# Performance work log

Measured on AMD Instinct MI355X. Metric: run time of the kernel, lower is better.

Reference implementation:

```python
"""Hybrid diffusion / flow-matching backbone: 4 layers of a parallel-branch trunk.

Each layer: adaLN-modulated RMSNorm -> ONE combined input projection whose columns are
partitioned into (a) differential-attention heads (2-D axial rotary on latent tokens) and
(b) chunked spatial-gating MLP groups (gMLP style, 128-position chunks, bidirectional),
plus two per-channel sigmoid branch gates. Each branch is projected to D_MODEL, the branches
are merged by the sigmoid gates, then one output projection; gated residual add.
Then adaLN-modulated RMSNorm -> SwiGLU FFN -> gated residual add.
Context tokens are an un-noised prefix through the same weights, modulated by c_ctx,
reading only context; latent queries attend to all latent keys plus all context keys
in one softmax per map.

Inputs: x (BATCH, SEQ, D_MODEL), c (BATCH, D_MODEL), ctx (BATCH, CTX_LEN, D_MODEL),
c_ctx (D_MODEL,), per-layer parameters stacked on a leading DEPTH axis.
Output: (BATCH, SEQ, D_MODEL) latent stream after the final RMSNorm.
"""
import math
import jax, jax.numpy as jnp
from jax import lax

D_MODEL = 1024
BATCH = 16
SEQ = 2048
DEPTH = 4

CTX_LEN = 256
GRID_W = 64
ATTN_HEADS = 4
QK_DIM = 64
V_DIM = 2 * QK_DIM
ATTN_WIDTH = ATTN_HEADS * V_DIM
QK_WIDTH = ATTN_HEADS * 2 * QK_DIM
CHUNK = 128
SG_GROUPS = 4
SG_GROUP_DIM = 128
SG_WIDTH = SG_GROUPS * SG_GROUP_DIM
D_FF = ((8 * D_MODEL // 3 + 255) // 256) * 256
Q_BLOCK = 128
ROPE_THETA = 10000.0
EPS = 1e-6

K_OFF = 0
V_OFF = K_OFF + QK_WIDTH
Q_OFF = V_OFF + ATTN_WIDTH
U_OFF = Q_OFF + QK_WIDTH
SGV_OFF = U_OFF + SG_WIDTH
GATE_OFF = SGV_OFF + SG_WIDTH
IN_WIDTH = GATE_OFF + 2 * D_MODEL


def rms_norm(x, g):
    xf = x.astype(jnp.float32)
    y = xf * lax.rsqrt(jnp.mean(xf * xf, axis=-1, keepdims=True) + EPS)
    return (y * g.astype(jnp.float32)).astype(x.dtype)


def layer_norm(x, g):
    xf = x.astype(jnp.float32)
    mu = jnp.mean(xf, axis=-1, keepdims=True)
    var = jnp.mean(jnp.square(xf - mu), axis=-1, keepdims=True)
    return ((xf - mu) * lax.rsqrt(var + EPS) * g.astype(jnp.float32)).astype(x.dtype)


def modulate(h, shift, scale):
    return h * (1 + scale) + shift


def axial_rope_tables(n_tokens, dtype):
    rows = n_tokens // GRID_W
    row = jnp.broadcast_to(jnp.arange(rows)[:, None], (rows, GRID_W)).reshape(-1).astype(jnp.float32)
    col = jnp.broadcast_to(jnp.arange(GRID_W)[None, :], (rows, GRID_W)).reshape(-1).astype(jnp.float32)
    half = QK_DIM // 2
    inv = 1.0 / (ROPE_THETA ** (jnp.arange(0, half, 2, dtype=jnp.float32) / half))
    ang_r = row[:, None] * inv[None, :]
    ang_c = col[:, None] * inv[None, :]
    return (jnp.cos(ang_r).astype(dtype), jnp.sin(ang_r).astype(dtype),
            jnp.cos(ang_c).astype(dtype), jnp.sin(ang_c).astype(dtype))


def rotate(x, cos, sin):
    x1, x2 = jnp.split(x, 2, axis=-1)
    return jnp.concatenate([x1 * cos - x2 * sin, x2 * cos + x1 * sin], axis=-1)


def apply_rope2d(x, tables):
    cr, sr, cc, sc = [t[None, :, None, None, :] for t in tables]
    half = QK_DIM // 2
    return jnp.concatenate([rotate(x[..., :half], cr, sr), rotate(x[..., half:], cc, sc)], axis=-1)


def diff_softmax_attend(q, k, v, lam):
    s = jnp.einsum('bqhmd,bkhmd->bhmqk', q, k).astype(jnp.float32) * (QK_DIM ** -0.5)
    p = jax.nn.softmax(s, axis=-1)
    p = p[:, :, 0] - lam * p[:, :, 1]
    return jnp.einsum('bhqk,bkhd->bqhd', p.astype(v.dtype), v)


def latent_diff_attention(q, k_all, v_all, lam):
    B, S = q.shape[0], q.shape[1]
    nb = S // Q_BLOCK
    qb = q.reshape(B, nb, Q_BLOCK, ATTN_HEADS, 2, QK_DIM).swapaxes(0, 1)
    out = lax.map(lambda blk: diff_softmax_attend(blk, k_all, v_all, lam), qb)
    return out.swapaxes(0, 1).reshape(B, S, ATTN_HEADS, V_DIM)


def diff_head_out(o, subln_g, lam_init):
    B, T = o.shape[0], o.shape[1]
    return (rms_norm(o, subln_g) * (1.0 - lam_init)).reshape(B, T, ATTN_WIDTH)


def spatial_gating(u, v, norm_g, w_s, b_s):
    B, T = v.shape[0], v.shape[1]
    vc = layer_norm(v, norm_g).reshape(B, T // CHUNK, CHUNK, SG_GROUPS, SG_GROUP_DIM)
    mixed = jnp.einsum('gpq,bnqgd->bnpgd', w_s, vc) + b_s.T[None, None, :, :, None]
    return u * mixed.reshape(B, T, SG_WIDTH)


def merge_branches(attn, sg, gates, w_a, w_sg, w_o):
    ga, gb = jnp.split(jax.nn.sigmoid(gates), 2, axis=-1)
    return (ga * (attn @ w_a) + gb * (sg @ w_sg)) @ w_o


def swiglu(h, w_in, w_out):
    a, b = jnp.split(h @ w_in, 2, axis=-1)
    return (jax.nn.silu(a) * b) @ w_out


def qk_heads(p):
    return p.reshape(p.shape[0], p.shape[1], ATTN_HEADS, 2, QK_DIM)


def v_heads(p):
    return p.reshape(p.shape[0], p.shape[1], ATTN_HEADS, V_DIM)


def setup_inputs(seed: int = 0) -> dict:
    key = jax.random.key(seed)
    ks = jax.random.split(key, 24)
    f32 = jnp.float32
    nrm = lambda k, shape, s: jax.random.normal(k, shape, f32) * s
    return {
        'x': nrm(ks[0], (BATCH, SEQ, D_MODEL), 1.0),
        'c': nrm(ks[1], (BATCH, D_MODEL), 1.0),
        'ctx': nrm(ks[2], (BATCH, CTX_LEN, D_MODEL), 1.0),
        'c_ctx': nrm(ks[3], (D_MODEL,), 1.0),
        'ada_w': nrm(ks[4], (DEPTH, D_MODEL, 6 * D_MODEL), 0.5 * D_MODEL ** -0.5),
        'ada_b': nrm(ks[5], (DEPTH, 6 * D_MODEL), 0.02),
        'norm1_g': 1.0 + nrm(ks[6], (DEPTH, D_MODEL), 0.02),
        'w_in': nrm(ks[7], (DEPTH, D_MODEL, IN_WIDTH), D_MODEL ** -0.5),
        'lambda_q1': nrm(ks[8], (DEPTH, QK_DIM), 0.1),
        'lambda_k1': nrm(ks[9], (DEPTH, QK_DIM), 0.1),
        'lambda_q2': nrm(ks[10], (DEPTH, QK_DIM), 0.1),
        'lambda_k2': nrm(ks[11], (DEPTH, QK_DIM), 0.1),
        'subln_g': 1.0 + nrm(ks[12], (DEPTH, V_DIM), 0.02),
        'sg_norm_g': 1.0 + nrm(ks[13], (DEPTH, SG_WIDTH), 0.02),
        'sg_w': nrm(ks[14], (DEPTH, SG_GROUPS, CHUNK, CHUNK), CHUNK ** -0.5),
        'sg_b': 1.0 + nrm(ks[15], (DEPTH, SG_GROUPS, CHUNK), 0.01),
        'w_branch_attn': nrm(ks[16], (DEPTH, ATTN_WIDTH, D_MODEL), ATTN_WIDTH ** -0.5),
        'w_branch_sg': nrm(ks[17], (DEPTH, SG_WIDTH, D_MODEL), SG_WIDTH ** -0.5),
        'w_out': nrm(ks[18], (DEPTH, D_MODEL, D_MODEL), D_MODEL ** -0.5),
        'norm2_g': 1.0 + nrm(ks[19], (DEPTH, D_MODEL), 0.02),
        'w_ffn_in': nrm(ks[20], (DEPTH, D_MODEL, 2 * D_FF), D_MODEL ** -0.5),
        'w_ffn_out': nrm(ks[21], (DEPTH, D_FF, D_MODEL), D_FF ** -0.5),
        'final_g': 1.0 + nrm(ks[22], (D_MODEL,), 0.02),
    }


def reference(x, c, ctx, c_ctx, ada_w, ada_b, norm1_g, w_in, lambda_q1, lambda_k1,
              lambda_q2, lambda_k2, subln_g, sg_norm_g, sg_w, sg_b, w_branch_attn,
              w_branch_sg, w_out, norm2_g, w_ffn_in, w_ffn_out, final_g):
    S = x.shape[1]
    tables = axial_rope_tables(S, x.dtype)
    silu_c = jax.nn.silu(c)
    silu_cc = jax.nn.silu(c_ctx)
    x_l, x_c = x, ctx
    for i in range(DEPTH):
        last = i == DEPTH - 1
        mod_l = (silu_c @ ada_w[i] + ada_b[i])[:, None, :]
        mod_c = silu_cc @ ada_w[i] + ada_b[i]
        sh1_l, sc1_l, g1_l, sh2_l, sc2_l, g2_l = jnp.split(mod_l, 6, axis=-1)
        sh1_c, sc1_c, g1_c, sh2_c, sc2_c, g2_c = jnp.split(mod_c, 6, axis=-1)
        lam_init = 0.8 - 0.6 * math.exp(-0.3 * i)
        lam = (jnp.exp(jnp.sum(lambda_q1[i].astype(jnp.float32) * lambda_k1[i].astype(jnp.float32)))
               - jnp.exp(jnp.sum(lambda_q2[i].astype(jnp.float32) * lambda_k2[i].astype(jnp.float32)))
               + lam_init)

        h_l = modulate(rms_norm(x_l, norm1_g[i]), sh1_l, sc1_l)
        h_c = modulate(rms_norm(x_c, norm1_g[i]), sh1_c, sc1_c)
        p_l = h_l @ w_in[i]
        p_c = h_c @ (w_in[i][:, :Q_OFF] if last else w_in[i])

        k_c = qk_heads(p_c[..., K_OFF:V_OFF])
        v_c = v_heads(p_c[..., V_OFF:Q_OFF])
        k_l = apply_rope2d(qk_heads(p_l[..., K_OFF:V_OFF]), tables)
        v_l = v_heads(p_l[..., V_OFF:Q_OFF])
        q_l = apply_rope2d(qk_heads(p_l[..., Q_OFF:U_OFF]), tables)
        k_all = jnp.concatenate([k_c, k_l], axis=1)
        v_all = jnp.concatenate([v_c, v_l], axis=1)

        attn_l = diff_head_out(latent_diff_attention(q_l, k_all, v_all, lam), subln_g[i], lam_init)
        sg_l = spatial_gating(jax.nn.gelu(p_l[..., U_OFF:SGV_OFF]), jax.nn.gelu(p_l[..., SGV_OFF:GATE_OFF]),
                              sg_norm_g[i], sg_w[i], sg_b[i])
        mix_l = merge_branches(attn_l, sg_l, p_l[..., GATE_OFF:], w_branch_attn[i], w_branch_sg[i], w_out[i])
        x_l = x_l + g1_l * mix_l

        if not last:
            q_c = qk_heads(p_c[..., Q_OFF:U_OFF])
            attn_c = diff_head_out(diff_softmax_attend(q_c, k_c, v_c, lam), subln_g[i], lam_init)
            sg_c = spatial_gating(jax.nn.gelu(p_c[..., U_OFF:SGV_OFF]), jax.nn.gelu(p_c[..., SGV_OFF:GATE_OFF]),
                                  sg_norm_g[i], sg_w[i], sg_b[i])
            mix_c = merge_branches(attn_c, sg_c, p_c[..., GATE_OFF:], w_branch_attn[i], w_branch_sg[i], w_out[i])
            x_c = x_c + g1_c * mix_c

        f_l = swiglu(modulate(rms_norm(x_l, norm2_g[i]), sh2_l, sc2_l), w_ffn_in[i], w_ffn_out[i])
        x_l = x_l + g2_l * f_l
        if not last:
            f_c = swiglu(modulate(rms_norm(x_c, norm2_g[i]), sh2_c, sc2_c), w_ffn_in[i], w_ffn_out[i])
            x_c = x_c + g2_c * f_c

    return rms_norm(x_l, final_g)
```

## Files before the change

kernel.hip:

```cpp
#include <hip/hip_runtime.h>
#include <hip/hip_cooperative_groups.h>
#include <cstdio>
#include <cstdint>
#include <cmath>
namespace cg = cooperative_groups;
#ifndef COOP
#define COOP 1
#endif
#ifndef DUP_GEMM
#define DUP_GEMM 0
#endif
#ifndef DUP_ATTN
#define DUP_ATTN 0
#endif
namespace pg8 {
#define PG8_LAS __attribute__((address_space(3)))
typedef unsigned short bf16_t;
typedef short bf16x8 __attribute__((ext_vector_type(8)));
typedef float f32x4 __attribute__((ext_vector_type(4)));
typedef unsigned u32x4 __attribute__((ext_vector_type(4)));
constexpr int BM = 256, BK = 64, HALF = 128, HTB = HALF * BK * 2  , STAGE_BYTES = 8 * HTB, NXCD = 8, WGM = 8;

__host__ __device__ __forceinline__ int lds_byte(int r, int c) { const int st = (r >> 4) * 2 + (c >> 5), rr = r & 15, cc = c & 31, ob = rr * 64 + cc * 2; return st * 1024 + (ob ^ (((ob >> 9) & 1) << 5)); }
__host__ __device__ __forceinline__ void stage_rc(int b, int& R, int& C) { const int st = b / 1024, sb = b % 1024, swz = sb ^ (((sb >> 9) & 1) << 5); R = (st >> 1) * 16 + swz / 64; C = (st & 1) * 32 + (swz % 64) / 2; }
// ... 255 lines not shown
    __device__ __forceinline__ void operator()(const f32x4 (&acc)[2][2][4][2], const Unit& u, int wr, int wc, int fr, int fq) const {
        const int row0 = u.pm * 256; const bool latent = row0 < RL;
        const float* gp = gate + (size_t)(latent ? (row0 >> 11) : 16) * 6144;
        const float* bp = latent ? base_l + (size_t)row0 * DM : base_c + (size_t)(row0 - RL) * DM;
        float* op = latent ? out_l + (size_t)row0 * DM : out_c + (size_t)(row0 - RL) * DM;
        const int col0 = u.pn * 256 + wc * 32 + 4 * fq;
        f32x4 gv[2][2];
#pragma unroll
        for (int bj = 0; bj < 2; ++bj)
#pragma unroll
            for (int n = 0; n < 2; ++n) gv[bj][n] = *(const f32x4*)(gp + col0 + bj * 128 + n * 16);
#pragma unroll
        for (int ai = 0; ai < 2; ++ai)
#pragma unroll
            for (int m = 0; m < 4; ++m) { const size_t off = (size_t)(wr * 64 + fr + ai * 128 + m * 16) * DM + col0;
#pragma unroll
                for (int bj = 0; bj < 2; ++bj)
#pragma unroll
                    for (int n = 0; n < 2; ++n) { const f32x4 b = *(const f32x4*)(bp + off + bj * 128 + n * 16); *(f32x4*)(op + off + bj * 128 + n * 16) = b + gv[bj][n] * acc[ai][bj][m][n]; } }
    }
};
struct EpiFfn1 {
    static constexpr bool PERM = true, AFTER_DRAIN = false;
    bf16_t* act;
    __device__ __forceinline__ void operator()(const f32x4 (&acc)[2][2][4][2], const Unit& u, int wr, int wc, int fr, int fq) const {
        const int rbase = u.pm * 256 + wr * 64 + fr, col0 = u.pn * 128 + wc * 32 + 8 * fq;
#pragma unroll
        for (int ai = 0; ai < 2; ++ai)
#pragma unroll
            for (int m = 0; m < 4; ++m) { const f32x4 a0 = acc[ai][0][m][0], a1 = acc[ai][0][m][1], b0 = acc[ai][1][m][0], b1 = acc[ai][1][m][1]; float y[8];
#pragma unroll
                for (int j = 0; j < 4; ++j) { y[j] = siluf_(a0[j]) * b0[j]; y[4 + j] = siluf_(a1[j]) * b1[j]; }
                u32x4 w; w.x = pk2(y[0], y[1]); w.y = pk2(y[2], y[3]); w.z = pk2(y[4], y[5]); w.w = pk2(y[6], y[7]);
                *(u32x4*)(act + (size_t)(rbase + ai * 128 + m * 16) * DFF + col0) = w; }
    }
};

template <int MODE> __device__ __forceinline__ void transpose_item(const float* W, int K, int N, bf16_t* WT, LAS float* scr, int item, int lane) {
    const int nblk = N / 32, kb = item / nblk, nb = item % nblk, k0 = 64 * kb, n0 = 32 * nb, i = lane & 31;
    int srccol;
    if (MODE == 1) { const bool qk = (n0 < 512) || (n0 >= 1024 && n0 < 1536); srccol = n0 + (qk ? ((i & 1) * 16 + (i >> 1)) : i); }
    else if (MODE == 2) { const int pn = nb >> 3, half = (nb >> 2) & 1, jb = nb & 3; srccol = half * DFF + 128 * pn + 32 * jb + i; }
    else srccol = n0 + i;
#pragma unroll 8
    for (int t = 0; t < 32; ++t) { const int kk = 2 * t + (lane >> 5); scr[kk * 33 + i] = W[(size_t)(k0 + kk) * N + srccol]; }
    LDS_WAIT();
    const int c = lane & 7;
#pragma unroll
    for (int j = 0; j < 4; ++j) { const int n = (lane >> 3) + 8 * j; const LAS float* s = scr + (8 * c) * 33 + n;
        u32x4 o; o.x = pk2(s[0 * 33], s[1 * 33]); o.y = pk2(s[2 * 33], s[3 * 33]); o.z = pk2(s[4 * 33], s[5 * 33]); o.w = pk2(s[6 * 33], s[7 * 33]);
        *(u32x4*)(WT + (size_t)(n0 + n) * K + k0 + 8 * c) = o; }
    LDS_WAIT();
}
__device__ __forceinline__ void convert_layer_weights(const Params& p, int layer, LAS unsigned char* lds, int wid, int lane) {
    LAS float* scr = (LAS float*)(lds + wid * 8448);
    const int gw = blockIdx.x * 8 + wid, NGW = gridDim.x * 8;
    unsigned char* ws = p.ws;
    const float* w_in = p.in[7] + (size_t)layer * DM * INW; const float* w_a = p.in[16] + (size_t)layer * 512 * DM; const float* w_sg = p.in[17] + (size_t)layer * 512 * DM;
    const float* w_o = p.in[18] + (size_t)layer * DM * DM; const float* w_f1 = p.in[20] + (size_t)layer * DM * 2 * DFF; const float* w_f2 = p.in[21] + (size_t)layer * DFF * DM;
    constexpr int I_IN = 16 * 144, I_A = 8 * 32, I_O = 16 * 32, I_F1 = 16 * 176, I_F2 = 44 * 32, NIT = I_IN + 2 * I_A + I_O + I_F1 + I_F2;
    for (int it = gw; it < NIT; it += NGW) {
        int r = it;
        if (r < I_IN) { transpose_item<1>(w_in, DM, INW, (bf16_t*)(ws + WS_WIN), scr, r, lane); continue; } r -= I_IN;
        if (r < I_A) { transpose_item<0>(w_a, 512, DM, (bf16_t*)(ws + WS_WA), scr, r, lane); continue; } r -= I_A;
        if (r < I_A) { transpose_item<0>(w_sg, 512, DM, (bf16_t*)(ws + WS_WSG), scr, r, lane); continue; } r -= I_A;
        if (r < I_O) { transpose_item<0>(w_o, DM, DM, (bf16_t*)(ws + WS_WO), scr, r, lane); continue; } r -= I_O;
        if (r < I_F1) { transpose_item<2>(w_f1, DM, 2 * DFF, (bf16_t*)(ws + WS_WF1), scr, r, lane); continue; } r -= I_F1;
        transpose_item<0>(w_f2, DFF, DM, (bf16_t*)(ws + WS_WF2), scr, r, lane);
    }
}
__device__ __forceinline__ void norm_row(const float* xrow, bf16_t* hrow, const float* g, const float* sh, const float* sc, int lane) {
    f32x4 v[4]; float ss = 0.f;
#pragma unroll
    for (int j = 0; j < 4; ++j) { v[j] = ((const f32x4*)xrow)[lane + 64 * j]; ss += (v[j].x * v[j].x + v[j].y * v[j].y) + (v[j].z * v[j].z + v[j].w * v[j].w); }
    const float rstd = 1.0f / sqrtf(wave_sum(ss) * (1.0f / DM) + EPS);
#pragma unroll
    for (int j = 0; j < 4; ++j) { const f32x4 gg = ((const f32x4*)g)[lane + 64 * j], s1 = ((const f32x4*)sc)[lane + 64 * j], s0 = ((const f32x4*)sh)[lane + 64 * j];
        const f32x4 y = (v[j] * rstd) * gg * (s1 + 1.0f) + s0;
        u32x2 w; w.x = pk2(y.x, y.y); w.y = pk2(y.z, y.w); ((u32x2*)hrow)[lane + 64 * j] = w; }
}
__device__ __forceinline__ void norm_phase(const Params& p, int layer, int which  , int nrows, int wid, int lane) {
    const float* xl = (layer == 0 && which == 0) ? p.in[0] : p.out;
    const float* xc = (layer == 0 && which == 0) ? p.in[2] : (const float*)(p.ws + WS_XC);
    const float* g = (which == 0 ? p.in[6] : p.in[19]) + layer * DM;
    const float* mod = (const float*)(p.ws + WS_MOD) + (size_t)layer * 17 * 6144 + (which == 0 ? 0 : 3) * DM;
    bf16_t* H = (bf16_t*)(p.ws + WS_H);
    const int gw = blockIdx.x * 8 + wid, NGW = gridDim.x * 8;
    for (int r = gw; r < nrows; r += NGW) {
        const bool latent = r < RL; const int vec = latent ? (r >> 11) : 16;
        const float* xr = latent ? xl + (size_t)r * DM : xc + (size_t)(r - RL) * DM;
        norm_row(xr, H + (size_t)r * DM, g, mod + (size_t)vec * 6144, mod + (size_t)vec * 6144 + DM, lane);
    }
}
__device__ __forceinline__ void prologue_phase(const Params& p, LAS unsigned char* lds, int tid, int wid, int lane) {
    LAS float* sct = (LAS float*)lds;
    LAS float* red = (LAS float*)(lds + 81920);
    const float* c = p.in[1]; const float* cctx = p.in[3];
    for (int idx = tid; idx < 17 * 1024; idx += 512) { const int v = idx >> 10, k = idx & 1023; const float cv = (v < 16) ? c[v * 1024 + k] : cctx[k]; sct[k * 20 + v] = cv / (1.0f + expf(-cv)); }
    __syncthreads();
    float* mod = (float*)(p.ws + WS_MOD);
    for (int it = blockIdx.x; it < 4 * 96; it += gridDim.x) {
        const int layer = it / 96, nb = it % 96;
        const float* W = p.in[4] + (size_t)layer * DM * 6144 + nb * 64 + lane;
        float acc[17];
#pragma unroll
        for (int v = 0; v < 17; ++v) acc[v] = 0.f;
#pragma unroll 4
        for (int kk = 0; kk < 128; ++kk) { const int k = wid * 128 + kk; const float w = W[(size_t)k * 6144];
            const LAS f32x4* s4 = (const LAS f32x4*)(sct + k * 20);
            const f32x4 a = s4[0], b = s4[1], cc = s4[2], d = s4[3], e = s4[4];
            acc[0] += w * a.x; acc[1] += w * a.y; acc[2] += w * a.z; acc[3] += w * a.w; acc[4] += w * b.x; acc[5] += w * b.y; acc[6] += w * b.z; acc[7] += w * b.w;
            acc[8] += w * cc.x; acc[9] += w * cc.y; acc[10] += w * cc.z; acc[11] += w * cc.w; acc[12] += w * d.x; acc[13] += w * d.y; acc[14] += w * d.z; acc[15] += w * d.w; acc[16] += w * e.x; }
#pragma unroll
        for (int v = 0; v < 17; ++v) red[(wid * 17 + v) * 64 + lane] = acc[v];
        __syncthreads();
        for (int o = tid; o < 17 * 64; o += 512) { const int v = o >> 6, l = o & 63; float s = 0.f;
#pragma unroll
            for (int w = 0; w < 8; ++w) s += red[(w * 17 + v) * 64 + l];
            mod[((size_t)layer * 17 + v) * 6144 + nb * 64 + l] = s + p.in[5][layer * 6144 + nb * 64 + l]; }
        __syncthreads();
    }
    if (blockIdx.x == 0) {
        float* rope = (float*)(p.ws + WS_ROPE);
        for (int t = tid; t < 1024; t += 512) { const int pos = t >> 4, m = t & 15;
            double pw = 1.0; for (int i = 0; i < (m >> 2); ++i) pw *= 10.0;
            pw *= (m & 3) == 0 ? 1.0 : (m & 3) == 1 ? 1.7782794100389228 : (m & 3) == 2 ? 3.1622776601683795 : 5.623413251903491;
            const float inv = 1.0f / (float)pw; const float angf = (float)pos * inv;
            double a = (double)angf; const double twopi = 6.283185307179586476925286766559; a -= twopi * rint(a / twopi);
            double sn = 0.0, cs = 0.0, term = 1.0;
            for (int n = 0; n < 30; n += 2) { cs += ((n & 2) ? -term : term); term *= a / (double)(n + 1); sn += ((n & 2) ? -term : term); term *= a / (double)(n + 2); }
            rope[pos * 32 + m] = (float)cs; rope[pos * 32 + 16 + m] = (float)sn; }
    }
    if (blockIdx.x == 1 && wid < 4) {
        const float a = p.in[8][wid * 64 + lane] * p.in[9][wid * 64 + lane], b = p.in[10][wid * 64 + lane] * p.in[11][wid * 64 + lane];
        const float sa = wave_sum(a), sb = wave_sum(b);
        if (lane == 0) ((float*)(p.ws + WS_LAM))[wid] = expf(sa) - expf(sb) + ((const LAS float*)(lds + 143360 + 200))[wid];
    }
    { bf16_t* sgw = (bf16_t*)(p.ws + WS_SGW); const float* src = p.in[14];
      for (int i = blockIdx.x * 512 + tid; i < 4 * 4 * 128 * 128 / 2; i += gridDim.x * 512) ((unsigned*)sgw)[i] = pk2(src[2 * i], src[2 * i + 1]); }
}

struct AttnArgs { const bf16_t* Q; const bf16_t* K; const bf16_t* VT; bf16_t* O; const float* subln; float lam, oscale; };
constexpr int AKB = 64 * 272, AVB = 128 * 144;
__device__ __forceinline__ void attn_unit(LAS unsigned char* lds, const AttnArgs& a, int b, int h, int qrow0, int ntiles, int tid, int wid, int lane) {
    const int qb = wid >> 1, mp = wid & 1, r32 = lane & 31, hi = lane >> 5;
    const int kch = tid & 15, krow = tid >> 4, vch = tid & 7, vrow = tid >> 3;
    const bf16_t* kctx = a.K + (size_t)(RL + b * CTXL + krow) * 512 + h * 128 + kch * 8;
    const bf16_t* klat = a.K + (size_t)(b * SEQ + krow) * 512 + h * 128 + kch * 8;
    const bf16_t* vsrc = a.VT + ((size_t)((b * 4 + h) * 128 + vrow)) * NKEYS + vch * 8;
    u32x4 kr0, kr1, vr0, vr1;
#define ATT_LOADK(j) do { const bf16_t* kp_ = ((j) < 4) ? kctx + (size_t)(64 * (j)) * 512 : klat + (size_t)(64 * ((j) - 4)) * 512; kr0 = *(const u32x4*)kp_; kr1 = *(const u32x4*)(kp_ + 32 * 512); } while (0)
#define ATT_LOADV(j) do { vr0 = *(const u32x4*)(vsrc + 64 * (j)); vr1 = *(const u32x4*)(vsrc + (size_t)64 * NKEYS + 64 * (j)); } while (0)
#define ATT_STOREK(j) do { *(LAS u32x4*)(lds + ((j) & 1) * AKB + krow * 272 + kch * 16) = kr0; *(LAS u32x4*)(lds + ((j) & 1) * AKB + (krow + 32) * 272 + kch * 16) = kr1; } while (0)
#define ATT_STOREV(j) do { *(LAS u32x4*)(lds + 2 * AKB + ((j) & 1) * AVB + vrow * 144 + vch * 16) = vr0; *(LAS u32x4*)(lds + 2 * AKB + ((j) & 1) * AVB + (vrow + 64) * 144 + vch * 16) = vr1; } while (0)
    bf16x8 qf[4];
    { const bf16_t* qp = a.Q + (size_t)(qrow0 + qb * 32 + r32) * 512 + h * 128 + mp * 64 + hi * 8;
#pragma unroll
      for (int ks = 0; ks < 4; ++ks) qf[ks] = *(const bf16x8*)(qp + ks * 16); }
    ATT_LOADK(0); ATT_STOREK(0);
    __syncthreads();
    f32x16 o[4];
#pragma unroll
    for (int d = 0; d < 4; ++d)
#pragma unroll
        for (int r = 0; r < 16; ++r) o[d][r] = 0.f;
    float mref = 0.f, lsum = 0.f, alpha_pend = 1.f; bool pend = false; f32x16 negm, s0, s1; bf16x8 pf[4];
#pragma unroll
    for (int r = 0; r < 16; ++r) negm[r] = 0.f;
    constexpr float THR = 8.0f;
#define ATT_QK(t) do { const LAS unsigned char* Kp = lds + ((t) & 1) * AKB + r32 * 272 + (mp * 64 + hi * 8) * 2; \
        _Pragma("unroll") for (int ks = 0; ks < 4; ++ks) { \
            const bf16x8 k0 = *(const LAS bf16x8*)(Kp + ks * 32), k1 = *(const LAS bf16x8*)(Kp + 32 * 272 + ks * 32); \
            if (ks == 0) { s0 = __builtin_amdgcn_mfma_f32_32x32x16_bf16(k0, qf[0], negm, 0, 0, 0); s1 = __builtin_amdgcn_mfma_f32_32x32x16_bf16(k1, qf[0], negm, 0, 0, 0); } \
            else { s0 = __builtin_amdgcn_mfma_f32_32x32x16_bf16(k0, qf[ks], s0, 0, 0, 0); s1 = __builtin_amdgcn_mfma_f32_32x32x16_bf16(k1, qf[ks], s1, 0, 0, 0); } } } while (0)
#define ATT_CHECK(first) do { float mx = __builtin_fmaxf(__builtin_fmaxf(s0[0], s1[0]), s0[1]); \
        _Pragma("unroll") for (int r = 2; r < 16; r += 2) mx = __builtin_fmaxf(__builtin_fmaxf(mx, s0[r]), s0[r + 1]); \
        _Pragma("unroll") for (int r = 1; r < 16; r += 2) mx = __builtin_fmaxf(__builtin_fmaxf(mx, s1[r]), s1[(r + 1) & 15]); \
        pend = false; \
        if ((first) || __any(mx > THR)) { mx = fmaxf(mx, __shfl_xor(mx, 32)); \
            const float delta = (first) ? mx : fmaxf(mx, 0.f); alpha_pend = fast_exp2(-delta); mref += delta; lsum *= alpha_pend; pend = !(first); \
            _Pragma("unroll") for (int r = 0; r < 16; ++r) { negm[r] = -mref; s0[r] -= delta; s1[r] -= delta; } } } while (0)
#define ATT_EXPSUM() do { float ps = 0.f; _Pragma("unroll") for (int r = 0; r < 16; ++r) { s0[r] = fast_exp2(s0[r]); s1[r] = fast_exp2(s1[r]); ps += s0[r] + s1[r]; } lsum += ps; } while (0)
#define ATT_PACK() do { u32x4 w; \
        w.x = pk2(s0[0], s0[1]); w.y = pk2(s0[2], s0[3]); w.z = pk2(s0[4], s0[5]); w.w = pk2(s0[6], s0[7]); pf[0] = __builtin_bit_cast(bf16x8, w); \
        w.x = pk2(s0[8], s0[9]); w.y = pk2(s0[10], s0[11]); w.z = pk2(s0[12], s0[13]); w.w = pk2(s0[14], s0[15]); pf[1] = __builtin_bit_cast(bf16x8, w); \
        w.x = pk2(s1[0], s1[1]); w.y = pk2(s1[2], s1[3]); w.z = pk2(s1[4], s1[5]); w.w = pk2(s1[6], s1[7]); pf[2] = __builtin_bit_cast(bf16x8, w); \
        w.x = pk2(s1[8], s1[9]); w.y = pk2(s1[10], s1[11]); w.z = pk2(s1[12], s1[13]); w.w = pk2(s1[14], s1[15]); pf[3] = __builtin_bit_cast(bf16x8, w); } while (0)
#define ATT_PV(t) do { const LAS unsigned char* Vp = lds + 2 * AKB + ((t) & 1) * AVB + r32 * 144 + hi * 16; \
        _Pragma("unroll") for (int s4 = 0; s4 < 4; ++s4) _Pragma("unroll") for (int d = 0; d < 4; ++d) { \
            const bf16x8 vf = *(const LAS bf16x8*)(Vp + d * 32 * 144 + s4 * 32); o[d] = __builtin_amdgcn_mfma_f32_32x32x16_bf16(vf, pf[s4], o[d], 0, 0, 0); } } while (0)
#define ATT_RESC() do { if (pend) { _Pragma("unroll") for (int d = 0; d < 4; ++d) _Pragma("unroll") for (int r = 0; r < 16; ++r) o[d][r] *= alpha_pend; } } while (0)
    ATT_LOADK(1); ATT_LOADV(0);
    ATT_QK(0); ATT_CHECK(true); ATT_EXPSUM(); ATT_PACK();
    ATT_STOREK(1); ATT_STOREV(0);
    __syncthreads();
    for (int t = 1; t < ntiles; ++t) {
        if (t + 1 < ntiles) ATT_LOADK(t + 1);
        ATT_LOADV(t);
        ATT_QK(t);
        ATT_CHECK(false);
        __builtin_amdgcn_sched_barrier(0);
        { bf16x8 pfo[4] = {pf[0], pf[1], pf[2], pf[3]};
          const LAS unsigned char* Vp = lds + 2 * AKB + ((t - 1) & 1) * AVB + r32 * 144 + hi * 16;
          float ps = 0.f;
#pragma unroll
          for (int s4 = 0; s4 < 4; ++s4) {
#pragma unroll
              for (int d = 0; d < 4; ++d) { const bf16x8 vf = *(const LAS bf16x8*)(Vp + d * 32 * 144 + s4 * 32); o[d] = __builtin_amdgcn_mfma_f32_32x32x16_bf16(vf, pfo[s4], o[d], 0, 0, 0); }
              if (s4 < 2) {
#pragma unroll
                  for (int r = 8 * s4; r < 8 * s4 + 8; ++r) { s0[r] = fast_exp2(s0[r]); ps += s0[r]; }
              } else {
#pragma unroll
                  for (int r = 8 * (s4 - 2); r < 8 * (s4 - 2) + 8; ++r) { s1[r] = fast_exp2(s1[r]); ps += s1[r]; }
              }
          }
          lsum += ps;
          asm volatile("" : "+v"(s0), "+v"(s1), "+v"(lsum));
          __builtin_amdgcn_sched_group_barrier(0x100, 2, 0);
#pragma unroll
          for (int i = 0; i < 16; ++i) { __builtin_amdgcn_sched_group_barrier(0x008, 1, 0); __builtin_amdgcn_sched_group_barrier(0x100, 1, 0); __builtin_amdgcn_sched_group_barrier(0x002, 4, 0); }
        }
        __builtin_amdgcn_sched_barrier(0);
        ATT_RESC();
        ATT_PACK();
        if (t + 1 < ntiles) ATT_STOREK(t + 1);
        ATT_STOREV(t);
        __syncthreads();
    }
    ATT_PV(ntiles - 1);
    __syncthreads();
#undef ATT_QK
#undef ATT_CHECK
#undef ATT_EXPSUM
#undef ATT_PACK
#undef ATT_PV
#undef ATT_RESC
#undef ATT_LOADK
#undef ATT_LOADV
#undef ATT_STOREK
#undef ATT_STOREV
    const float ltot = lsum + __shfl_xor(lsum, 32), inv = 1.0f / ltot;
    LAS float* X = (LAS float*)lds;
    if (mp == 1) {
#pragma unroll
        for (int d = 0; d < 4; ++d)
#pragma unroll
            for (int r = 0; r < 16; ++r) X[(qb * 64 + d * 16 + r) * 64 + lane] = o[d][r] * inv;
    }
    __syncthreads();
    if (mp == 0) {
        float ss = 0.f;
#pragma unroll
        for (int d = 0; d < 4; ++d)
#pragma unroll
            for (int r = 0; r < 16; ++r) { const float v = o[d][r] * inv - a.lam * X[(qb * 64 + d * 16 + r) * 64 + lane]; o[d][r] = v; ss += v * v; }
        ss += __shfl_xor(ss, 32);
        const float rn = a.oscale / sqrtf(ss * (1.0f / 128.0f) + EPS);
        bf16_t* op = a.O + (size_t)(qrow0 + qb * 32 + r32) * 512 + h * 128 + 4 * hi;
#pragma unroll
        for (int d = 0; d < 4; ++d)
#pragma unroll
            for (int g4 = 0; g4 < 4; ++g4) { const f32x4 gv = *(const f32x4*)(a.subln + d * 32 + 8 * g4 + 4 * hi);
                u32x2 w; w.x = pk2(o[d][4 * g4] * rn * gv.x, o[d][4 * g4 + 1] * rn * gv.y); w.y = pk2(o[d][4 * g4 + 2] * rn * gv.z, o[d][4 * g4 + 3] * rn * gv.w);
                *(u32x2*)(op + d * 32 + 8 * g4) = w; }
    }
    __syncthreads();
}
__device__ __forceinline__ void sg_unit(LAS unsigned char* lds, int R0, const bf16_t* SV, bf16_t* U, const float* ng, const bf16_t* sgw, const float* sgb, int tid, int wid, int lane) {
    LAS float* st = (LAS float*)(lds + 139264);
    for (int i = 0; i < 16; ++i) { const int row = wid * 16 + i;
        const u32x4 x = *(const u32x4*)(SV + (size_t)(R0 + row) * 512 + lane * 8);
        const float f0 = bflo(x.x), f1 = bfhi(x.x), f2 = bflo(x.y), f3 = bfhi(x.y), f4 = bflo(x.z), f5 = bfhi(x.z), f6 = bflo(x.w), f7 = bfhi(x.w);
        const float mean = wave_sum(((f0 + f1) + (f2 + f3)) + ((f4 + f5) + (f6 + f7))) * (1.0f / 512.0f);
        const float d0 = f0 - mean, d1 = f1 - mean, d2 = f2 - mean, d3 = f3 - mean, d4 = f4 - mean, d5 = f5 - mean, d6 = f6 - mean, d7 = f7 - mean;
        const float var = wave_sum(((d0 * d0 + d1 * d1) + (d2 * d2 + d3 * d3)) + ((d4 * d4 + d5 * d5) + (d6 * d6 + d7 * d7))) * (1.0f / 512.0f);
        if (lane == 0) { st[row * 2] = mean; st[row * 2 + 1] = 1.0f / sqrtf(var + EPS); } }
    __syncthreads();
    { const f32x4 sv = *(const LAS f32x4*)(st + lane * 4);
      for (int t = 0; t < 8; ++t) { const int cb = wid * 8 + t;
        const u32x4 x0 = *(const u32x4*)(SV + (size_t)(R0 + 2 * lane) * 512 + cb * 8), x1 = *(const u32x4*)(SV + (size_t)(R0 + 2 * lane + 1) * 512 + cb * 8);
        const f32x4 g0 = *(const f32x4*)(ng + cb * 8), g1 = *(const f32x4*)(ng + cb * 8 + 4);
        LAS unsigned char* wp = lds + (cb * 8) * 272 + lane * 4;
        *(LAS unsigned*)(wp + 0 * 272) = pk2((bflo(x0.x) - sv.x) * sv.y * g0.x, (bflo(x1.x) - sv.z) * sv.w * g0.x);
        *(LAS unsigned*)(wp + 1 * 272) = pk2((bfhi(x0.x) - sv.x) * sv.y * g0.y, (bfhi(x1.x) - sv.z) * sv.w * g0.y);
        *(LAS unsigned*)(wp + 2 * 272) = pk2((bflo(x0.y) - sv.x) * sv.y * g0.z, (bflo(x1.y) - sv.z) * sv.w * g0.z);
        *(LAS unsigned*)(wp + 3 * 272) = pk2((bfhi(x0.y) - sv.x) * sv.y * g0.w, (bfhi(x1.y) - sv.z) * sv.w * g0.w);
        *(LAS unsigned*)(wp + 4 * 272) = pk2((bflo(x0.z) - sv.x) * sv.y * g1.x, (bflo(x1.z) - sv.z) * sv.w * g1.x);
        *(LAS unsigned*)(wp + 5 * 272) = pk2((bfhi(x0.z) - sv.x) * sv.y * g1.y, (bfhi(x1.z) - sv.z) * sv.w * g1.y);
        *(LAS unsigned*)(wp + 6 * 272) = pk2((bflo(x0.w) - sv.x) * sv.y * g1.z, (bflo(x1.w) - sv.z) * sv.w * g1.z);
        *(LAS unsigned*)(wp + 7 * 272) = pk2((bfhi(x0.w) - sv.x) * sv.y * g1.w, (bfhi(x1.w) - sv.z) * sv.w * g1.w); } }
    __syncthreads();
    { const int g = wid >> 1, ph = wid & 1, r32 = lane & 31, hi = lane >> 5;
      for (int pbi = 0; pbi < 2; ++pbi) { const int pcol = (ph * 2 + pbi) * 32 + r32;
        f32x16 acc[4];
#pragma unroll
        for (int d = 0; d < 4; ++d)
#pragma unroll
            for (int r = 0; r < 16; ++r) acc[d][r] = 0.f;
        const bf16_t* wrow = sgw + ((size_t)g * 128 + pcol) * 128 + hi * 8;
        const LAS unsigned char* ap = lds + (g * 128 + r32) * 272 + hi * 16;
#pragma unroll
        for (int ks = 0; ks < 8; ++ks) { const bf16x8 bf = *(const bf16x8*)(wrow + ks * 16);
#pragma unroll
            for (int d = 0; d < 4; ++d) { const bf16x8 af = *(const LAS bf16x8*)(ap + d * 32 * 272 + ks * 32); acc[d] = __builtin_amdgcn_mfma_f32_32x32x16_bf16(af, bf, acc[d], 0, 0, 0); } }
        const float bias = sgb[g * 128 + pcol];
        bf16_t* up = U + (size_t)(R0 + pcol) * 512 + g * 128 + 4 * hi;
#pragma unroll
        for (int d = 0; d < 4; ++d)
#pragma unroll
            for (int g4 = 0; g4 < 4; ++g4) { const u32x2 uu = *(const u32x2*)(up + d * 32 + 8 * g4);
                u32x2 w; w.x = pk2(bflo(uu.x) * (acc[d][4 * g4] + bias), bfhi(uu.x) * (acc[d][4 * g4 + 1] + bias)); w.y = pk2(bflo(uu.y) * (acc[d][4 * g4 + 2] + bias), bfhi(uu.y) * (acc[d][4 * g4 + 3] + bias));
                *(u32x2*)(up + d * 32 + 8 * g4) = w; } } }
    __syncthreads();
}
__device__ __forceinline__ void mixer_phase(const Params& p, int layer, bool last, LAS unsigned char* lds, int tid, int wid, int lane) {
    AttnArgs a; a.Q = (const bf16_t*)(p.ws + WS_Q); a.K = (const bf16_t*)(p.ws + WS_K); a.VT = (const bf16_t*)(p.ws + WS_VT); a.O = (bf16_t*)(p.ws + WS_O);
    a.subln = p.in[12] + layer * 128; a.lam = ((const float*)(p.ws + WS_LAM))[layer]; a.oscale = 1.0f - ((const LAS float*)(lds + 143360 + 200))[layer];
    const int n_ctx_att = last ? 0 : 128, n_sg = last ? 256 : 288, n_items = 1024 + n_ctx_att + n_sg, G = gridDim.x;
    for (int rep = 0; rep < (DUP_ATTN ? 2 : 1); ++rep)
    for (int it = blockIdx.x; it < (rep == 0 ? n_items : 1024); it += G) {
        if (it < 1024) {
            int bh, qblk;
            if (G == 256) { const int c = it & 255, round = it >> 8, x = c & 7, slot = c >> 3; bh = round * 16 + x * 2 + (slot >> 4); qblk = slot & 15; } else { bh = it >> 4; qblk = it & 15; }
            attn_unit(lds, a, bh >> 2, bh & 3, (bh >> 2) * SEQ + qblk * 128, 36, tid, wid, lane);
        } else if (it < 1024 + n_ctx_att) { const int r = it - 1024, bh = r >> 1, half = r & 1;
            attn_unit(lds, a, bh >> 2, bh & 3, RL + (bh >> 2) * CTXL + half * 128, 4, tid, wid, lane);
        } else { const int n = it - 1024 - n_ctx_att;
            sg_unit(lds, n * 128, (const bf16_t*)(p.ws + WS_SV), (bf16_t*)(p.ws + WS_U), p.in[13] + layer * 512, (const bf16_t*)(p.ws + WS_SGW) + (size_t)layer * 4 * 128 * 128, p.in[15] + layer * 512, tid, wid, lane);
        }
    }
}
__device__ __forceinline__ void final_phase(const Params& p, int wid, int lane) {
    const float* g = p.in[22]; const int gw = blockIdx.x * 8 + wid, NGW = gridDim.x * 8;
// ... 105 lines not shown
    q.in[21] = (const float*)(const __attribute__((address_space(1))) float*)ldsp64(P, 21);
    q.in[22] = (const float*)(const __attribute__((address_space(1))) float*)ldsp64(P, 22);
    q.out = (float*)(__attribute__((address_space(1))) float*)ldsp64(P, 23); q.ws = (unsigned char*)(__attribute__((address_space(1))) unsigned char*)ldsp64(P, 24);
    q.lam_init[0] = __uint_as_float(__builtin_amdgcn_readfirstlane(P[50]));
    q.lam_init[1] = __uint_as_float(__builtin_amdgcn_readfirstlane(P[51]));
    q.lam_init[2] = __uint_as_float(__builtin_amdgcn_readfirstlane(P[52]));
    q.lam_init[3] = __uint_as_float(__builtin_amdgcn_readfirstlane(P[53]));
    q.lo = 0; q.hi = 0;
    return q;
}
__global__ void __launch_bounds__(512) fwd_kernel(Params kp) {
    extern __shared__ __attribute__((aligned(16))) unsigned char lds_raw[];
    LAS unsigned char* lds = (LAS unsigned char*)lds_raw;
    const int G = gridDim.x, lo = kp.lo, hi = kp.hi;
    if (threadIdx.x == 0) { LAS unsigned long long* P = (LAS unsigned long long*)(lds + LDSP_OFF);
        P[0] = (unsigned long long)kp.in[0];
        P[1] = (unsigned long long)kp.in[1];
        P[2] = (unsigned long long)kp.in[2];
        P[3] = (unsigned long long)kp.in[3];
        P[4] = (unsigned long long)kp.in[4];
        P[5] = (unsigned long long)kp.in[5];
        P[6] = (unsigned long long)kp.in[6];
        P[7] = (unsigned long long)kp.in[7];
        P[8] = (unsigned long long)kp.in[8];
        P[9] = (unsigned long long)kp.in[9];
        P[10] = (unsigned long long)kp.in[10];
        P[11] = (unsigned long long)kp.in[11];
        P[12] = (unsigned long long)kp.in[12];
        P[13] = (unsigned long long)kp.in[13];
        P[14] = (unsigned long long)kp.in[14];
        P[15] = (unsigned long long)kp.in[15];
        P[16] = (unsigned long long)kp.in[16];
        P[17] = (unsigned long long)kp.in[17];
        P[18] = (unsigned long long)kp.in[18];
        P[19] = (unsigned long long)kp.in[19];
        P[20] = (unsigned long long)kp.in[20];
        P[21] = (unsigned long long)kp.in[21];
        P[22] = (unsigned long long)kp.in[22];
        P[23] = (unsigned long long)kp.out; P[24] = (unsigned long long)kp.ws;
        LAS float* Pf = (LAS float*)(lds + LDSP_OFF + 200);
        Pf[0] = kp.lam_init[0]; Pf[1] = kp.lam_init[1]; Pf[2] = kp.lam_init[2]; Pf[3] = kp.lam_init[3];
        volatile LAS unsigned* st = (volatile LAS unsigned*)(lds + LDSP_OFF + 256); st[0] = 0u; st[1] = 0u; }
    __syncthreads();
    if (hi - lo > 2) { const XcdBarrier b0 = xcd_barrier_post((unsigned*)kp.ws, (volatile LAS unsigned*)(lds + LDSP_OFF + 256)); if (threadIdx.x == 0) ((volatile LAS unsigned*)(lds + LDSP_OFF + 256))[2] = b0.x; }
    __syncthreads();
#define FRESH() int tid = threadIdx.x; asm volatile("" : "+v"(tid)); const int lane = tid & 63, wid = __builtin_amdgcn_readfirstlane(tid >> 6); (void)lane; (void)wid; (void)tid; const Params p = load_params(lds); unsigned char* ws = p.ws; (void)ws
    int ph = 0;
#ifndef PHM
#define PHM 0xffff
#endif
#define RUNS(k) ((k) >= lo && (k) < hi)
#define SEAM() do { if (RUNS(ph) && RUNS(ph + 1)) { if (ph == 0) cg::this_grid().sync(); else { XcdBarrier xb_; xb_.bar = (unsigned*)(__attribute__((address_space(1))) unsigned*)ldsp64((LAS const unsigned*)(lds + LDSP_OFF), 24); \
        xb_.x = ((volatile LAS unsigned*)(lds + LDSP_OFF + 256))[2]; xb_.st = (volatile LAS unsigned*)(lds + LDSP_OFF + 256); xcd_barrier(xb_); } } ++ph; } while (0)
    if ((PHM & 1) && RUNS(ph)) { FRESH(); prologue_phase(p, lds, tid, wid, lane); __syncthreads(); convert_layer_weights(p, 0, lds, wid, lane); }
    SEAM();
    for (int layer = 0; layer < DEPTH; ++layer) {
        const bool last = layer == DEPTH - 1;
        const int M = last ? RL : RT;
        if ((PHM & 2) && RUNS(ph)) { FRESH(); if (layer > 0) convert_layer_weights(p, layer, lds, wid, lane); norm_phase(p, layer, 0, RT, wid, lane); }
        SEAM();
        if ((PHM & 4) && RUNS(ph)) for (int rep = 0; rep < (DUP_GEMM ? 2 : 1); ++rep) { FRESH();
            EpiG1 E{(bf16_t*)(ws + WS_K), (bf16_t*)(ws + WS_VT), (bf16_t*)(ws + WS_Q), (bf16_t*)(ws + WS_U), (bf16_t*)(ws + WS_SV), (bf16_t*)(ws + WS_G), (const float*)(ws + WS_ROPE), 0};
            pg8::Gemm g{(const bf16_t*)(ws + WS_H), (const bf16_t*)(ws + WS_WIN), M, INW, DM}; pg8::StaticOrder S; S.init(M, INW, G, (int)blockIdx.x);
            pg8::gemm_phase<EpiG1, pg8::StaticOrder, true, true>(lds, g, S, E);
            if (last) {
                EpiG1 E2 = E; E2.row_off = RL;
                pg8::Gemm g2{(const bf16_t*)(ws + WS_H) + (size_t)RL * DM, (const bf16_t*)(ws + WS_WIN), RC, 1024, DM}; pg8::StaticOrder S2; S2.init(RC, 1024, G, (int)blockIdx.x);
                pg8::gemm_phase<EpiG1, pg8::StaticOrder, true, true>(lds, g2, S2, E2);
            }
        }
        SEAM();
        if ((PHM & 8) && RUNS(ph)) { FRESH(); mixer_phase(p, layer, last, lds, tid, wid, lane); }
        SEAM();
        if ((PHM & 16) && RUNS(ph)) for (int rep = 0; rep < (DUP_GEMM ? 2 : 1); ++rep) { FRESH();
            pg8::StaticOrder S; S.init(M, DM, G, (int)blockIdx.x);
            { EpiMerge<1> E{(const bf16_t*)(ws + WS_G), (bf16_t*)(ws + WS_H)}; pg8::Gemm g{(const bf16_t*)(ws + WS_O), (const bf16_t*)(ws + WS_WA), M, DM, 512};
              pg8::gemm_phase<EpiMerge<1>, pg8::StaticOrder, true, true>(lds, g, S, E); }
            { EpiMerge<2> E{(const bf16_t*)(ws + WS_G), (bf16_t*)(ws + WS_H)}; pg8::Gemm g{(const bf16_t*)(ws + WS_U), (const bf16_t*)(ws + WS_WSG), M, DM, 512};
              pg8::gemm_phase<EpiMerge<2>, pg8::StaticOrder, true, true>(lds, g, S, E); }
        }
        SEAM();
        if ((PHM & 32) && RUNS(ph)) { FRESH();
            const float* modl = (const float*)(ws + WS_MOD) + (size_t)layer * 17 * 6144;
            const float* xl_in = layer == 0 ? p.in[0] : p.out; const float* xc_in = layer == 0 ? p.in[2] : (const float*)(ws + WS_XC);
            EpiResid E{xl_in, xc_in, p.out, (float*)(ws + WS_XC), modl + 2 * DM};
            pg8::Gemm g{(const bf16_t*)(ws + WS_H), (const bf16_t*)(ws + WS_WO), M, DM, DM}; pg8::StaticOrder S; S.init(M, DM, G, (int)blockIdx.x);
            pg8::gemm_phase<EpiResid, pg8::StaticOrder, true, true>(lds, g, S, E);
        }
        SEAM();
        if ((PHM & 64) && RUNS(ph)) { FRESH(); norm_phase(p, layer, 1, M, wid, lane); }
        SEAM();
        if ((PHM & 128) && RUNS(ph)) for (int rep = 0; rep < (DUP_GEMM ? 2 : 1); ++rep) { FRESH();
            EpiFfn1 E{(bf16_t*)(ws + WS_ACT)};
            pg8::Gemm g{(const bf16_t*)(ws + WS_H), (const bf16_t*)(ws + WS_WF1), M, 2 * DFF, DM}; pg8::StaticOrder S; S.init(M, 2 * DFF, G, (int)blockIdx.x);
            pg8::gemm_phase<EpiFfn1, pg8::StaticOrder, true, true>(lds, g, S, E);
        }
        SEAM();
        if ((PHM & 256) && RUNS(ph)) { FRESH();
            const float* modl = (const float*)(ws + WS_MOD) + (size_t)layer * 17 * 6144;
            EpiResid E{p.out, (const float*)(ws + WS_XC), p.out, (float*)(ws + WS_XC), modl + 5 * DM};
            pg8::Gemm g{(const bf16_t*)(ws + WS_ACT), (const bf16_t*)(ws + WS_WF2), M, DM, DFF}; pg8::StaticOrder S; S.init(M, DM, G, (int)blockIdx.x);
            pg8::gemm_phase<EpiResid, pg8::StaticOrder, true, true>(lds, g, S, E);
        }
        SEAM();
    }
    if ((PHM & 512) && RUNS(ph)) { FRESH(); final_phase(p, wid, lane); }
#undef RUNS
#undef SEAM
}

extern "C" void kernel_launch(void* const* d_in, const int* in_sizes, int n_in, void* d_out, int out_size, void* d_ws, size_t ws_size, hipStream_t stream) {
    static int grid = 0;
    if (grid == 0) {
        if (n_in != 23 || out_size != RL * DM || ws_size < WS_END) { fprintf(stderr, "kernel_launch: unexpected shapes (n_in %d out %d ws %zu)\n", n_in, out_size, ws_size); grid = -1; return; }
        int dev = 0, cus = 0, per_cu = 0;
        hipGetDevice(&dev); hipDeviceGetAttribute(&cus, hipDeviceAttributeMultiprocessorCount, dev);
        if (hipFuncSetAttribute((const void*)fwd_kernel, hipFuncAttributeMaxDynamicSharedMemorySize, LDS_BYTES) != hipSuccess) { fprintf(stderr, "kernel_launch: hipFuncSetAttribute failed\n"); grid = -1; return; }
        if (hipOccupancyMaxActiveBlocksPerMultiprocessor(&per_cu, (const void*)fwd_kernel, 512, LDS_BYTES) != hipSuccess || per_cu < 1) { fprintf(stderr, "kernel_launch: occupancy query says %d\n", per_cu); per_cu = 1; }
        (void)hipGetLastError();
        grid = cus * per_cu;
        if (grid > 256) grid = 256;
    }
    if (grid < 0) return;
    Params p{};
    for (int i = 0; i < 23; ++i) p.in[i] = (const float*)d_in[i];
    p.out = (float*)d_out; p.ws = (unsigned char*)d_ws;
    for (int i = 0; i < 4; ++i) p.lam_init[i] = (float)(0.8 - 0.6 * std::exp(-0.3 * (double)i));
#if COOP
    if (hipMemsetAsync(d_ws, 0, 16384, stream) != hipSuccess) { fprintf(stderr, "kernel_launch: memset of barrier words failed\n"); return; }
    p.lo = 0; p.hi = NPHASE;
    void* args[] = {&p};
    hipError_t e = hipLaunchCooperativeKernel((const void*)fwd_kernel, dim3(grid), dim3(512), args, LDS_BYTES, stream);
    if (e != hipSuccess) fprintf(stderr, "cooperative launch failed: %s (grid %d)\n", hipGetErrorString(e), grid);
#else
    for (int k = 0; k < NPHASE; ++k) { p.lo = k; p.hi = k + 1; hipLaunchKernelGGL(fwd_kernel, dim3(grid), dim3(512), LDS_BYTES, stream, p); }
#endif
}
```

Baseline: 7.238 ms.

## Overlap next-layer weight conversion with FFN2 tail and tune attention/SG loops

When the grid is 256 blocks, blocks 64 and up convert most of the next layer's weights right after their FFN2 GEMM tiles. Only the F2 portion is left to the norm phase, which is meant to hide conversion work in GEMM tail idle time. The attention softmax now subtracts a running max reference inside the exp rather than rewriting scores and the MFMA accumulator init, and the scheduling group barriers are retuned. The spatial-gating loads are batched into registers up front, and the prologue unroll is raised. These add register pressure and assume the wave-quantization idle blocks match the tile schedule.

Measured after the change: 7.164 ms. No clear change (-1.0%).

```diff
diff --git a/kernel.hip b/kernel.hip
--- a/kernel.hip
+++ b/kernel.hip
@@ -331,14 +331,14 @@
         *(u32x4*)(WT + (size_t)(n0 + n) * K + k0 + 8 * c) = o; }
     LDS_WAIT();
 }
-__device__ __forceinline__ void convert_layer_weights(const Params& p, int layer, LAS unsigned char* lds, int wid, int lane) {
+constexpr int CV_IN = 16 * 144, CV_A = 8 * 32, CV_O = 16 * 32, CV_F1 = 16 * 176, CV_F2 = 44 * 32, CV_NIT = CV_IN + 2 * CV_A + CV_O + CV_F1 + CV_F2;
+__device__ __forceinline__ void convert_layer_weights(const Params& p, int layer, int it_lo, int it_hi, int gw, int NGW, LAS unsigned char* lds, int wid, int lane) {
     LAS float* scr = (LAS float*)(lds + wid * 8448);
-    const int gw = blockIdx.x * 8 + wid, NGW = gridDim.x * 8;
     unsigned char* ws = p.ws;
     const float* w_in = p.in[7] + (size_t)layer * DM * INW; const float* w_a = p.in[16] + (size_t)layer * 512 * DM; const float* w_sg = p.in[17] + (size_t)layer * 512 * DM;
     const float* w_o = p.in[18] + (size_t)layer * DM * DM; const float* w_f1 = p.in[20] + (size_t)layer * DM * 2 * DFF; const float* w_f2 = p.in[21] + (size_t)layer * DFF * DM;
-    constexpr int I_IN = 16 * 144, I_A = 8 * 32, I_O = 16 * 32, I_F1 = 16 * 176, I_F2 = 44 * 32, NIT = I_IN + 2 * I_A + I_O + I_F1 + I_F2;
-    for (int it = gw; it < NIT; it += NGW) {
+    constexpr int I_IN = CV_IN, I_A = CV_A, I_O = CV_O, I_F1 = CV_F1;
+    for (int it = it_lo + gw; it < it_hi; it += NGW) {
         int r = it;
         if (r < I_IN) { transpose_item<1>(w_in, DM, INW, (bf16_t*)(ws + WS_WIN), scr, r, lane); continue; } r -= I_IN;
         if (r < I_A) { transpose_item<0>(w_a, 512, DM, (bf16_t*)(ws + WS_WA), scr, r, lane); continue; } r -= I_A;
@@ -384,7 +384,7 @@
         float acc[17];
 #pragma unroll
         for (int v = 0; v < 17; ++v) acc[v] = 0.f;
-#pragma unroll 4
+#pragma unroll 16
         for (int kk = 0; kk < 128; ++kk) { const int k = wid * 128 + kk; const float w = W[(size_t)k * 6144];
             const LAS f32x4* s4 = (const LAS f32x4*)(sct + k * 20);
             const f32x4 a = s4[0], b = s4[1], cc = s4[2], d = s4[3], e = s4[4];
@@ -443,23 +443,21 @@
     for (int d = 0; d < 4; ++d)
 #pragma unroll
         for (int r = 0; r < 16; ++r) o[d][r] = 0.f;
-    float mref = 0.f, lsum = 0.f, alpha_pend = 1.f; bool pend = false; f32x16 negm, s0, s1; bf16x8 pf[4];
-#pragma unroll
-    for (int r = 0; r < 16; ++r) negm[r] = 0.f;
+    float mref = 0.f, lsum = 0.f, alpha_pend = 1.f; bool pend = false; f32x16 s0, s1; bf16x8 pf[4];
+    const f32x16 zero16 = {0.f, 0.f, 0.f, 0.f, 0.f, 0.f, 0.f, 0.f, 0.f, 0.f, 0.f, 0.f, 0.f, 0.f, 0.f, 0.f};
     constexpr float THR = 8.0f;
 #define ATT_QK(t) do { const LAS unsigned char* Kp = lds + ((t) & 1) * AKB + r32 * 272 + (mp * 64 + hi * 8) * 2; \
         _Pragma("unroll") for (int ks = 0; ks < 4; ++ks) { \
             const bf16x8 k0 = *(const LAS bf16x8*)(Kp + ks * 32), k1 = *(const LAS bf16x8*)(Kp + 32 * 272 + ks * 32); \
-            if (ks == 0) { s0 = __builtin_amdgcn_mfma_f32_32x32x16_bf16(k0, qf[0], negm, 0, 0, 0); s1 = __builtin_amdgcn_mfma_f32_32x32x16_bf16(k1, qf[0], negm, 0, 0, 0); } \
+            if (ks == 0) { s0 = __builtin_amdgcn_mfma_f32_32x32x16_bf16(k0, qf[0], zero16, 0, 0, 0); s1 = __builtin_amdgcn_mfma_f32_32x32x16_bf16(k1, qf[0], zero16, 0, 0, 0); } \
             else { s0 = __builtin_amdgcn_mfma_f32_32x32x16_bf16(k0, qf[ks], s0, 0, 0, 0); s1 = __builtin_amdgcn_mfma_f32_32x32x16_bf16(k1, qf[ks], s1, 0, 0, 0); } } } while (0)
 #define ATT_CHECK(first) do { float mx = __builtin_fmaxf(__builtin_fmaxf(s0[0], s1[0]), s0[1]); \
         _Pragma("unroll") for (int r = 2; r < 16; r += 2) mx = __builtin_fmaxf(__builtin_fmaxf(mx, s0[r]), s0[r + 1]); \
         _Pragma("unroll") for (int r = 1; r < 16; r += 2) mx = __builtin_fmaxf(__builtin_fmaxf(mx, s1[r]), s1[(r + 1) & 15]); \
         pend = false; \
-        if ((first) || __any(mx > THR)) { mx = fmaxf(mx, __shfl_xor(mx, 32)); \
-            const float delta = (first) ? mx : fmaxf(mx, 0.f); alpha_pend = fast_exp2(-delta); mref += delta; lsum *= alpha_pend; pend = !(first); \
-            _Pragma("unroll") for (int r = 0; r < 16; ++r) { negm[r] = -mref; s0[r] -= delta; s1[r] -= delta; } } } while (0)
-#define ATT_EXPSUM() do { float ps = 0.f; _Pragma("unroll") for (int r = 0; r < 16; ++r) { s0[r] = fast_exp2(s0[r]); s1[r] = fast_exp2(s1[r]); ps += s0[r] + s1[r]; } lsum += ps; } while (0)
+        if ((first) || __any(mx - mref > THR)) { mx = fmaxf(mx, __shfl_xor(mx, 32)); \
+            const float nref = (first) ? mx : fmaxf(mx, mref); alpha_pend = fast_exp2(mref - nref); mref = nref; lsum *= alpha_pend; pend = !(first); } } while (0)
+#define ATT_EXPSUM() do { float ps = 0.f; _Pragma("unroll") for (int r = 0; r < 16; ++r) { s0[r] = fast_exp2(s0[r] - mref); s1[r] = fast_exp2(s1[r] - mref); ps += s0[r] + s1[r]; } lsum += ps; } while (0)
 #define ATT_PACK() do { u32x4 w; \
         w.x = pk2(s0[0], s0[1]); w.y = pk2(s0[2], s0[3]); w.z = pk2(s0[4], s0[5]); w.w = pk2(s0[6], s0[7]); pf[0] = __builtin_bit_cast(bf16x8, w); \
         w.x = pk2(s0[8], s0[9]); w.y = pk2(s0[10], s0[11]); w.z = pk2(s0[12], s0[13]); w.w = pk2(s0[14], s0[15]); pf[1] = __builtin_bit_cast(bf16x8, w); \
@@ -488,17 +486,17 @@
               for (int d = 0; d < 4; ++d) { const bf16x8 vf = *(const LAS bf16x8*)(Vp + d * 32 * 144 + s4 * 32); o[d] = __builtin_amdgcn_mfma_f32_32x32x16_bf16(vf, pfo[s4], o[d], 0, 0, 0); }
               if (s4 < 2) {
 #pragma unroll
-                  for (int r = 8 * s4; r < 8 * s4 + 8; ++r) { s0[r] = fast_exp2(s0[r]); ps += s0[r]; }
+                  for (int r = 8 * s4; r < 8 * s4 + 8; ++r) { s0[r] = fast_exp2(s0[r] - mref); ps += s0[r]; }
               } else {
 #pragma unroll
-                  for (int r = 8 * (s4 - 2); r < 8 * (s4 - 2) + 8; ++r) { s1[r] = fast_exp2(s1[r]); ps += s1[r]; }
+                  for (int r = 8 * (s4 - 2); r < 8 * (s4 - 2) + 8; ++r) { s1[r] = fast_exp2(s1[r] - mref); ps += s1[r]; }
               }
           }
           lsum += ps;
           asm volatile("" : "+v"(s0), "+v"(s1), "+v"(lsum));
-          __builtin_amdgcn_sched_group_barrier(0x100, 2, 0);
-#pragma unroll
-          for (int i = 0; i < 16; ++i) { __builtin_amdgcn_sched_group_barrier(0x008, 1, 0); __builtin_amdgcn_sched_group_barrier(0x100, 1, 0); __builtin_amdgcn_sched_group_barrier(0x002, 4, 0); }
+          __builtin_amdgcn_sched_group_barrier(0x100, 4, 0);
+#pragma unroll
+          for (int i = 0; i < 16; ++i) { __builtin_amdgcn_sched_group_barrier(0x008, 1, 0); __builtin_amdgcn_sched_group_barrier(0x100, 1, 0); __builtin_amdgcn_sched_group_barrier(0x002, 6, 0); }
         }
         __builtin_amdgcn_sched_barrier(0);
         ATT_RESC();
@@ -548,17 +546,24 @@
 }
 __device__ __forceinline__ void sg_unit(LAS unsigned char* lds, int R0, const bf16_t* SV, bf16_t* U, const float* ng, const bf16_t* sgw, const float* sgb, int tid, int wid, int lane) {
     LAS float* st = (LAS float*)(lds + 139264);
-    for (int i = 0; i < 16; ++i) { const int row = wid * 16 + i;
-        const u32x4 x = *(const u32x4*)(SV + (size_t)(R0 + row) * 512 + lane * 8);
+    { u32x4 xs[16];
+#pragma unroll
+      for (int i = 0; i < 16; ++i) xs[i] = *(const u32x4*)(SV + (size_t)(R0 + wid * 16 + i) * 512 + lane * 8);
+#pragma unroll
+      for (int i = 0; i < 16; ++i) { const int row = wid * 16 + i; const u32x4 x = xs[i];
         const float f0 = bflo(x.x), f1 = bfhi(x.x), f2 = bflo(x.y), f3 = bfhi(x.y), f4 = bflo(x.z), f5 = bfhi(x.z), f6 = bflo(x.w), f7 = bfhi(x.w);
         const float mean = wave_sum(((f0 + f1) + (f2 + f3)) + ((f4 + f5) + (f6 + f7))) * (1.0f / 512.0f);
         const float d0 = f0 - mean, d1 = f1 - mean, d2 = f2 - mean, d3 = f3 - mean, d4 = f4 - mean, d5 = f5 - mean, d6 = f6 - mean, d7 = f7 - mean;
         const float var = wave_sum(((d0 * d0 + d1 * d1) + (d2 * d2 + d3 * d3)) + ((d4 * d4 + d5 * d5) + (d6 * d6 + d7 * d7))) * (1.0f / 512.0f);
-        if (lane == 0) { st[row * 2] = mean; st[row * 2 + 1] = 1.0f / sqrtf(var + EPS); } }
+        if (lane == 0) { st[row * 2] = mean; st[row * 2 + 1] = 1.0f / sqrtf(var + EPS); } } }
     __syncthreads();
     { const f32x4 sv = *(const LAS f32x4*)(st + lane * 4);
+      u32x4 xa[8], xb[8];
+#pragma unroll
+      for (int t = 0; t < 8; ++t) { xa[t] = *(const u32x4*)(SV + (size_t)(R0 + 2 * lane) * 512 + (wid * 8 + t) * 8); xb[t] = *(const u32x4*)(SV + (size_t)(R0 + 2 * lane + 1) * 512 + (wid * 8 + t) * 8); }
+#pragma unroll
       for (int t = 0; t < 8; ++t) { const int cb = wid * 8 + t;
-        const u32x4 x0 = *(const u32x4*)(SV + (size_t)(R0 + 2 * lane) * 512 + cb * 8), x1 = *(const u32x4*)(SV + (size_t)(R0 + 2 * lane + 1) * 512 + cb * 8);
+        const u32x4 x0 = xa[t], x1 = xb[t];
         const f32x4 g0 = *(const f32x4*)(ng + cb * 8), g1 = *(const f32x4*)(ng + cb * 8 + 4);
         LAS unsigned char* wp = lds + (cb * 8) * 272 + lane * 4;
         *(LAS unsigned*)(wp + 0 * 272) = pk2((bflo(x0.x) - sv.x) * sv.y * g0.x, (bflo(x1.x) - sv.z) * sv.w * g0.x);
@@ -770,12 +775,13 @@
 #define RUNS(k) ((k) >= lo && (k) < hi)
 #define SEAM() do { if (RUNS(ph) && RUNS(ph + 1)) { if (ph == 0) cg::this_grid().sync(); else { XcdBarrier xb_; xb_.bar = (unsigned*)(__attribute__((address_space(1))) unsigned*)ldsp64((LAS const unsigned*)(lds + LDSP_OFF), 24); \
         xb_.x = ((volatile LAS unsigned*)(lds + LDSP_OFF + 256))[2]; xb_.st = (volatile LAS unsigned*)(lds + LDSP_OFF + 256); xcd_barrier(xb_); } } ++ph; } while (0)
-    if ((PHM & 1) && RUNS(ph)) { FRESH(); prologue_phase(p, lds, tid, wid, lane); __syncthreads(); convert_layer_weights(p, 0, lds, wid, lane); }
+    if ((PHM & 1) && RUNS(ph)) { FRESH(); prologue_phase(p, lds, tid, wid, lane); __syncthreads(); convert_layer_weights(p, 0, 0, CV_NIT, blockIdx.x * 8 + wid, gridDim.x * 8, lds, wid, lane); }
     SEAM();
     for (int layer = 0; layer < DEPTH; ++layer) {
         const bool last = layer == DEPTH - 1;
         const int M = last ? RL : RT;
-        if ((PHM & 2) && RUNS(ph)) { FRESH(); if (layer > 0) convert_layer_weights(p, layer, lds, wid, lane); norm_phase(p, layer, 0, RT, wid, lane); }
+        if ((PHM & 2) && RUNS(ph)) { FRESH(); if (layer > 0) convert_layer_weights(p, layer, G == 256 ? CV_NIT - CV_F2 : 0, CV_NIT, blockIdx.x * 8 + wid, G * 8, lds, wid, lane);
+            norm_phase(p, layer, 0, RT, wid, lane); }
         SEAM();
         if ((PHM & 4) && RUNS(ph)) for (int rep = 0; rep < (DUP_GEMM ? 2 : 1); ++rep) { FRESH();
             EpiG1 E{(bf16_t*)(ws + WS_K), (bf16_t*)(ws + WS_VT), (bf16_t*)(ws + WS_Q), (bf16_t*)(ws + WS_U), (bf16_t*)(ws + WS_SV), (bf16_t*)(ws + WS_G), (const float*)(ws + WS_ROPE), 0};
@@ -819,6 +825,7 @@
             EpiResid E{p.out, (const float*)(ws + WS_XC), p.out, (float*)(ws + WS_XC), modl + 5 * DM};
             pg8::Gemm g{(const bf16_t*)(ws + WS_ACT), (const bf16_t*)(ws + WS_WF2), M, DM, DFF}; pg8::StaticOrder S; S.init(M, DM, G, (int)blockIdx.x);
             pg8::gemm_phase<EpiResid, pg8::StaticOrder, true, true>(lds, g, S, E);
+            if (!last && G == 256 && blockIdx.x >= 64) convert_layer_weights(p, layer + 1, 0, CV_NIT - CV_F2, ((int)blockIdx.x - 64) * 8 + wid, 192 * 8, lds, wid, lane);
         }
         SEAM();
     }
```
